# Kernel tuning notes

Hardware: AMD Instinct MI355X
Metric: run time of the kernel (lower is better)

## Reference

```python
"""Two-layer interleaved hybrid decoder trunk (causal).

Layer i uses token mixer (i mod 2): mixer 0 = grouped S5 diagonal complex state-space layer
(ZOH discretisation, associative scan over positions, Re(C.state) + D*u, GELU + full GLU);
mixer 1 = sliding-window (128) grouped-query attention with rotary positions and learned
per-head attention sinks, computed in banded 128-query blocks. Every mixer and every SwiGLU
channel mixer is wrapped in sandwich RMSNorm (pre-norm on the input, post-norm on the output,
post-norm output added to the residual).

Inputs: x (BATCH, SEQ, D_MODEL) float32, positions (BATCH, SEQ) int32, plus weights.
Output: (BATCH, SEQ, D_MODEL).
"""
import math
import jax, jax.numpy as jnp
from jax import lax

D_MODEL = 4096
BATCH = 4
SEQ = 4096
DEPTH = 2

N_MIXERS = 2
N_S5_LAYERS = (DEPTH + 1) // 2
N_ATTN_LAYERS = DEPTH // 2

S5_GROUP = 16
S5_GROUPS = D_MODEL // S5_GROUP
S5_STATE = 64
DT_MIN = 1e-3
DT_MAX = 1e-1

HEAD_DIM = 64
N_Q_HEADS = D_MODEL // HEAD_DIM
N_KV_HEADS = 8
Q_PER_KV = N_Q_HEADS // N_KV_HEADS
WINDOW = 128
BLOCK = 128
ROPE_THETA = 10000.0
Q_WIDTH = N_Q_HEADS * HEAD_DIM
KV_WIDTH = N_KV_HEADS * HEAD_DIM

D_FF = -(-8 * D_MODEL // (3 * 256)) * 256

EPS = 1e-6


def rms_norm(x, g):
    xf = x.astype(jnp.float32)
    y = xf * lax.rsqrt(jnp.mean(xf * xf, axis=-1, keepdims=True) + EPS)
    return (y * g.astype(jnp.float32)).astype(x.dtype)


def s5_mixer(h, lam_re, lam_im, log_step, b_re, b_im, c_re, c_im, d_skip,
             w_out1, b_out1, w_out2, b_out2):
    f32 = jnp.float32
    bsz, seq, _ = h.shape
    hf = h.astype(f32)
    u = hf.reshape(bsz, seq, S5_GROUPS, S5_GROUP).astype(jnp.complex64)
    lam = lax.complex(lam_re.astype(f32), lam_im.astype(f32))
    step = jnp.exp(log_step.astype(f32))[:, None]
    lam_bar = jnp.exp(lam * step)
    b = lax.complex(b_re.astype(f32), b_im.astype(f32))
    b_bar = ((lam_bar - 1.0) / lam)[..., None] * b
    bu = jnp.einsum('gpc,blgc->blgp', b_bar, u)
    a = jnp.broadcast_to(lam_bar, bu.shape)

    def combine(left, right):
        a_l, b_l = left
        a_r, b_r = right
        return a_r * a_l, a_r * b_l + b_r

    _, states = lax.associative_scan(combine, (a, bu), axis=1)
    c = lax.complex(c_re.astype(f32), c_im.astype(f32))
    y = jnp.einsum('gcp,blgp->blgc', c, states).real.reshape(bsz, seq, D_MODEL)
    y = y + d_skip.astype(f32) * hf
    g = jax.nn.gelu(y).astype(h.dtype)
    return (g @ w_out1 + b_out1) * jax.nn.sigmoid(g @ w_out2 + b_out2)


def rope(x, positions):
    half = HEAD_DIM // 2
    inv_freq = jnp.power(ROPE_THETA, -jnp.arange(half, dtype=jnp.float32) / half)
    ang = positions.astype(jnp.float32)[..., None] * inv_freq
    cos = jnp.cos(ang)[:, :, None, :]
    sin = jnp.sin(ang)[:, :, None, :]
    xf = x.astype(jnp.float32)
    x1, x2 = xf[..., :half], xf[..., half:]
    return jnp.concatenate([x1 * cos - x2 * sin, x2 * cos + x1 * sin], axis=-1).astype(x.dtype)


def swa_mixer(h, positions, w_qkv, b_qkv, w_o, b_o, sinks):
    bsz, seq, _ = h.shape
    nblk = seq // BLOCK
    qkv = h @ w_qkv + b_qkv
    q, k, v = jnp.split(qkv, [Q_WIDTH, Q_WIDTH + KV_WIDTH], axis=-1)
    q = rope(q.reshape(bsz, seq, N_Q_HEADS, HEAD_DIM), positions)
    k = rope(k.reshape(bsz, seq, N_KV_HEADS, HEAD_DIM), positions)
    v = v.reshape(bsz, seq, N_KV_HEADS, HEAD_DIM)
    qb = q.reshape(bsz, nblk, BLOCK, N_KV_HEADS, Q_PER_KV, HEAD_DIM)

    def band(t):
        tb = t.reshape(bsz, nblk, BLOCK, N_KV_HEADS, HEAD_DIM)
        prev = jnp.pad(tb[:, :-1], ((0, 0), (1, 0), (0, 0), (0, 0), (0, 0)))
        return jnp.concatenate([prev, tb], axis=2)

    kb, vb = band(k), band(v)
    scores = jnp.einsum('bnqkgd,bnskd->bnkgqs', qb, kb).astype(jnp.float32) * (HEAD_DIM ** -0.5)
    qi = jnp.arange(BLOCK)[:, None]
    si = jnp.arange(2 * BLOCK)[None, :]
    diff = BLOCK + qi - si
    band_ok = (diff >= 0) & (diff < WINDOW)
    blk = jnp.arange(nblk)[:, None, None]
    in_seq = (blk * BLOCK - BLOCK + si[None]) >= 0
    mask = band_ok[None] & in_seq
    scores = jnp.where(mask[None, :, None, None], scores, -jnp.inf)
    sink = jnp.broadcast_to(
        sinks.astype(jnp.float32).reshape(1, 1, N_KV_HEADS, Q_PER_KV, 1, 1),
        scores.shape[:-1] + (1,))
    probs = jax.nn.softmax(jnp.concatenate([scores, sink], axis=-1), axis=-1)[..., :-1]
    out = jnp.einsum('bnkgqs,bnskd->bnqkgd', probs.astype(v.dtype), vb)
    out = out.reshape(bsz, seq, Q_WIDTH)
    return out @ w_o + b_o


def swiglu(h, w_gate, w_up, w_down):
    return (jax.nn.silu(h @ w_gate) * (h @ w_up)) @ w_down


def setup_inputs(seed: int = 0) -> dict:
    key = jax.random.key(seed)
    ks = jax.random.split(key, 32)
    f32 = jnp.float32

    def nrm(k, shape, scale):
        return jax.random.normal(k, shape, f32) * scale

    x = jax.random.normal(ks[0], (BATCH, SEQ, D_MODEL), f32)
    offsets = jax.random.randint(ks[1], (BATCH, 1), 0, 1024, dtype=jnp.int32)
    positions = (offsets + jnp.arange(SEQ, dtype=jnp.int32)[None, :]).astype(jnp.int32)

    norm_pre_mix = 1.0 + nrm(ks[2], (DEPTH, D_MODEL), 0.02)
    norm_post_mix = 1.0 + nrm(ks[3], (DEPTH, D_MODEL), 0.02)
    norm_pre_ffn = 1.0 + nrm(ks[4], (DEPTH, D_MODEL), 0.02)
    norm_post_ffn = 1.0 + nrm(ks[5], (DEPTH, D_MODEL), 0.02)

    ns = N_S5_LAYERS
    n_idx = jnp.arange(S5_STATE, dtype=f32)
    s5_lam_re = -0.5 + nrm(ks[6], (ns, S5_GROUPS, S5_STATE), 0.01)
    s5_lam_im = math.pi * n_idx + nrm(ks[7], (ns, S5_GROUPS, S5_STATE), 0.01)
    s5_log_step = jax.random.uniform(ks[8], (ns, S5_GROUPS), f32,
                                     math.log(DT_MIN), math.log(DT_MAX))
    s5_b_re = nrm(ks[9], (ns, S5_GROUPS, S5_STATE, S5_GROUP), (2 * S5_GROUP) ** -0.5)
    s5_b_im = nrm(ks[10], (ns, S5_GROUPS, S5_STATE, S5_GROUP), (2 * S5_GROUP) ** -0.5)
    s5_c_re = nrm(ks[11], (ns, S5_GROUPS, S5_GROUP, S5_STATE), (2 * S5_STATE) ** -0.5)
    s5_c_im = nrm(ks[12], (ns, S5_GROUPS, S5_GROUP, S5_STATE), (2 * S5_STATE) ** -0.5)
    s5_d = nrm(ks[13], (ns, D_MODEL), 1.0)
    s5_w_out1 = nrm(ks[14], (ns, D_MODEL, D_MODEL), D_MODEL ** -0.5)
    s5_b_out1 = nrm(ks[15], (ns, D_MODEL), 0.01)
    s5_w_out2 = nrm(ks[16], (ns, D_MODEL, D_MODEL), D_MODEL ** -0.5)
    s5_b_out2 = nrm(ks[17], (ns, D_MODEL), 0.01)

    na = N_ATTN_LAYERS
    attn_w_qkv = nrm(ks[18], (na, D_MODEL, Q_WIDTH + 2 * KV_WIDTH), D_MODEL ** -0.5)
    attn_b_qkv = nrm(ks[19], (na, Q_WIDTH + 2 * KV_WIDTH), 0.01)
    attn_w_o = nrm(ks[20], (na, Q_WIDTH, D_MODEL), Q_WIDTH ** -0.5)
    attn_b_o = nrm(ks[21], (na, D_MODEL), 0.01)
    attn_sinks = nrm(ks[22], (na, N_Q_HEADS), 0.5)

    ffn_w_gate = nrm(ks[23], (DEPTH, D_MODEL, D_FF), D_MODEL ** -0.5)
    ffn_w_up = nrm(ks[24], (DEPTH, D_MODEL, D_FF), D_MODEL ** -0.5)
    ffn_w_down = nrm(ks[25], (DEPTH, D_FF, D_MODEL), D_FF ** -0.5)

    return {
        "x": x, "positions": positions,
        "norm_pre_mix": norm_pre_mix, "norm_post_mix": norm_post_mix,
        "norm_pre_ffn": norm_pre_ffn, "norm_post_ffn": norm_post_ffn,
        "s5_lam_re": s5_lam_re, "s5_lam_im": s5_lam_im, "s5_log_step": s5_log_step,
        "s5_b_re": s5_b_re, "s5_b_im": s5_b_im, "s5_c_re": s5_c_re, "s5_c_im": s5_c_im,
        "s5_d": s5_d, "s5_w_out1": s5_w_out1, "s5_b_out1": s5_b_out1,
        "s5_w_out2": s5_w_out2, "s5_b_out2": s5_b_out2,
        "attn_w_qkv": attn_w_qkv, "attn_b_qkv": attn_b_qkv,
        "attn_w_o": attn_w_o, "attn_b_o": attn_b_o, "attn_sinks": attn_sinks,
        "ffn_w_gate": ffn_w_gate, "ffn_w_up": ffn_w_up, "ffn_w_down": ffn_w_down,
    }


def reference(x, positions, norm_pre_mix, norm_post_mix, norm_pre_ffn, norm_post_ffn,
              s5_lam_re, s5_lam_im, s5_log_step, s5_b_re, s5_b_im, s5_c_re, s5_c_im,
              s5_d, s5_w_out1, s5_b_out1, s5_w_out2, s5_b_out2,
              attn_w_qkv, attn_b_qkv, attn_w_o, attn_b_o, attn_sinks,
              ffn_w_gate, ffn_w_up, ffn_w_down):
    h = x
    for i in range(DEPTH):
        j = i // N_MIXERS
        hn = rms_norm(h, norm_pre_mix[i])
        if i % N_MIXERS == 0:
            m = s5_mixer(hn, s5_lam_re[j], s5_lam_im[j], s5_log_step[j],
                         s5_b_re[j], s5_b_im[j], s5_c_re[j], s5_c_im[j], s5_d[j],
                         s5_w_out1[j], s5_b_out1[j], s5_w_out2[j], s5_b_out2[j])
        else:
            m = swa_mixer(hn, positions, attn_w_qkv[j], attn_b_qkv[j],
                          attn_w_o[j], attn_b_o[j], attn_sinks[j])
        h = h + rms_norm(m, norm_post_mix[i])
        f = swiglu(rms_norm(h, norm_pre_ffn[i]), ffn_w_gate[i], ffn_w_up[i], ffn_w_down[i])
        h = h + rms_norm(f, norm_post_ffn[i])
    return h
```

## Files before the change

kernel.hip:

```cpp
#include <hip/hip_runtime.h>
#include <cstdio>
#include <cstdint>

namespace pg8 {
#define PG8_LAS __attribute__((address_space(3)))
typedef unsigned short bf16_t;
typedef short bf16x8 __attribute__((ext_vector_type(8)));
typedef float f32x4 __attribute__((ext_vector_type(4)));
typedef unsigned u32x4 __attribute__((ext_vector_type(4)));
constexpr int BM = 256, BK = 64, HALF = 128, HTB = HALF * BK * 2, STAGE_BYTES = 8 * HTB, NXCD = 8, WGM = 8;

__host__ __device__ __forceinline__ int lds_byte(int r, int c) { const int st = (r >> 4) * 2 + (c >> 5), rr = r & 15, cc = c & 31, ob = rr * 64 + cc * 2; return st * 1024 + (ob ^ (((ob >> 9) & 1) << 5)); }
__host__ __device__ __forceinline__ void stage_rc(int b, int& R, int& C) { const int st = b / 1024, sb = b % 1024, swz = sb ^ (((sb >> 9) & 1) << 5); R = (st >> 1) * 16 + swz / 64; C = (st & 1) * 32 + (swz % 64) / 2; }
__host__ __device__ __forceinline__ int perm32(int rho) { const int n = rho >> 4, i = rho & 15; return 8 * (i >> 2) + 4 * n + (i & 3); }

struct Unit { int pm, pn; };
struct Gemm { const bf16_t* A; const bf16_t* Bt; int M, N, K; };

struct StaticOrder {
    int nM, nN, nwg, G, c;
    __host__ __device__ void init(int M, int N, int G_, int c_) { nM = M / BM; nN = N / BM; nwg = nM * nN; G = G_; c = c_; }
    __host__ __device__ bool next(int i, Unit& u) const {
        const long L = (long)i * G + c; if (L >= nwg) return false;
        int wgid = (int)L; { const int q = nwg / NXCD, r = nwg % NXCD, xcd = wgid % NXCD, off = wgid / NXCD; wgid = (xcd < r ? xcd * (q + 1) : r * (q + 1) + (xcd - r) * q) + off; }
// ... 218 lines not shown
#undef PG8_SA
#undef PG8_SB
#undef PG8_STAGE
#undef PG8_LDA
#undef PG8_LDB
#undef PG8_MMA
#undef PG8_WAIT_V
#undef PG8_WAIT_L
#undef PG8_BAR
#undef PG8_SCHED
}
}

constexpr int NWAVES = 8;
constexpr int D = 4096, NB = 4, SEQ = 4096, M = NB * SEQ, FF = 11008;
constexpr int NGLU = 2 * D, NUP = 2 * FF, NQKV = 5120;
constexpr int S5G = 256, S5P = 64, S5C = 16;
constexpr float EPS = 1e-6f;

constexpr size_t MiB = 1u << 20;
constexpr size_t WS_CTL = 0, CTL_ZERO_BYTES = 1 * MiB;
constexpr size_t WS_RS = 1 * MiB;
constexpr size_t WS_WGLU = 2 * MiB, WS_WUP0 = 66 * MiB, WS_WDN0 = 238 * MiB, WS_WQKV = 324 * MiB, WS_WO = 364 * MiB, WS_WUP1 = 396 * MiB, WS_WDN1 = 568 * MiB;
constexpr size_t WS_HB = 654 * MiB, WS_GA = 782 * MiB, WS_MB = 910 * MiB, WS_ACT = 1038 * MiB, WS_END = 1382 * MiB;
constexpr size_t WS_Q = WS_ACT, WS_K = WS_ACT + 128 * MiB, WS_V = WS_ACT + 144 * MiB;
constexpr int CW_BAR = 4096;

constexpr int RING_OFF = 0, RING_BYTES = 131072;
constexpr int LDSCTL_OFF = RING_BYTES, MISC_OFF = LDSCTL_OFF + 320;
constexpr int LDS_BYTES = 147456;

#define GAS __attribute__((address_space(1)))
#define LAS __attribute__((address_space(3)))
typedef unsigned short bf16;
typedef unsigned v4u __attribute__((ext_vector_type(4)));
typedef unsigned v2u __attribute__((ext_vector_type(2)));
typedef float f32x4 __attribute__((ext_vector_type(4)));
typedef float f32x16 __attribute__((ext_vector_type(16)));
typedef short bf16x8 __attribute__((ext_vector_type(8)));
using bf16x2 = __attribute__((ext_vector_type(2))) __bf16;
typedef GAS unsigned gu32;
#define LDS_WAIT() asm volatile("s_waitcnt lgkmcnt(0)" ::: "memory")
#define VM_WAIT() asm volatile("s_waitcnt vmcnt(0)" ::: "memory")
__device__ __forceinline__ unsigned pk2(float lo, float hi) { return pg8::cvt_pk_bf16(lo, hi); }
__device__ __forceinline__ float bf_lo(unsigned w) { return __uint_as_float(w << 16); }
__device__ __forceinline__ float bf_hi(unsigned w) { return __uint_as_float(w & 0xffff0000u); }

#define XB_TMO      128
#define XB_XCNT(j)  (256  + 64 * (j))
#define XB_XSUB(j)  (1280 + 64 * (j))
#define XB_XGEN(j)  (2304 + 64 * (j))
#define XB_TOP      3328
#define XB_TOPGEN   3392
#define XCD_BAR_WORDS 3456
#define XB_SPIN_CAP (1u << 18)

__device__ __forceinline__ unsigned xb_ld(unsigned* p)              { return __hip_atomic_load(p, __ATOMIC_RELAXED, __HIP_MEMORY_SCOPE_AGENT); }
__device__ __forceinline__ unsigned xb_add(unsigned* p, unsigned v) { return __hip_atomic_fetch_add(p, v, __ATOMIC_RELAXED, __HIP_MEMORY_SCOPE_AGENT); }
__device__ __forceinline__ unsigned xb_xcc_id() { return (unsigned)__builtin_amdgcn_s_getreg((3 << 11) | 20) & 0xFu; }
#define XB_SPIN(cond, bar) do { unsigned _sp = 0; while (cond) { __builtin_amdgcn_s_sleep(1); \
    if ((++_sp & 255u) == 0u) { if (xb_ld(&(bar)[XB_TMO])) break; if (_sp > XB_SPIN_CAP) { atomicAdd(&(bar)[XB_TMO], 1u); break; } } } } while (0)

struct XcdBarrier {
    unsigned* bar; unsigned x;
    volatile LAS unsigned* st;
};
__device__ __forceinline__ XcdBarrier xcd_barrier_post(unsigned* bar, volatile LAS unsigned* st) {
    XcdBarrier b; b.bar = bar; b.x = xb_xcc_id(); b.st = st;
    if (threadIdx.x == 0) (void)xb_add(&bar[XB_XCNT(b.x)], 1u);
    return b;
}
__device__ __forceinline__ void xcd_barrier_complete(unsigned* bar, unsigned x, unsigned& nloc, unsigned& nx) {
    const unsigned G = gridDim.x * gridDim.y * gridDim.z;
    unsigned sum, cnt, mine, sp = 0u;
    for (;;) {
        sum = 0u; cnt = 0u; mine = 0u;
#pragma unroll
        for (unsigned j = 0; j < 16; ++j) { const unsigned c = xb_ld(&bar[XB_XCNT(j)]); sum += c; cnt += (c > 0u) ? 1u : 0u; mine = (j == x) ? c : mine; }
        if (sum == G) break;
        __builtin_amdgcn_s_sleep(1);
        if ((++sp & 255u) == 0u) { if (xb_ld(&bar[XB_TMO])) break; if (sp > XB_SPIN_CAP) { atomicAdd(&bar[XB_TMO], 1u); break; } }
    }
    nloc = mine > 0u ? mine : 1u; nx = cnt > 0u ? cnt : 1u;
}
__device__ __forceinline__ void xcd_barrier(const XcdBarrier& b) {
    asm volatile("s_waitcnt vmcnt(0)" ::: "memory");
    __syncthreads();
    if (threadIdx.x == 0) {
        unsigned* bar = b.bar;
        __builtin_amdgcn_s_waitcnt(0);
        unsigned nloc = b.st[0], nx = b.st[1];
        if (nloc == 0u) { xcd_barrier_complete(bar, b.x, nloc, nx); b.st[0] = nloc; b.st[1] = nx; }
        const unsigned old = xb_add(&bar[XB_XSUB(b.x)], 1u);
        const unsigned gen = old / nloc;
        if (old + 1u == (gen + 1u) * nloc) {
            __builtin_amdgcn_fence(__ATOMIC_RELEASE, "agent");
            asm volatile("s_waitcnt vmcnt(0)" ::: "memory");
            const unsigned og = xb_add(&bar[XB_TOP], 1u);
            const unsigned tg = og / nx;
            if (og + 1u == (tg + 1u) * nx) xb_add(&bar[XB_TOPGEN], 1u);
            else XB_SPIN(xb_ld(&bar[XB_TOPGEN]) == tg, bar);
            __builtin_amdgcn_fence(__ATOMIC_ACQUIRE, "agent");
            xb_add(&bar[XB_XGEN(b.x)], 1u);
            asm volatile("s_waitcnt vmcnt(0)" ::: "memory");
        } else {
            XB_SPIN(xb_ld(&bar[XB_XGEN(b.x)]) == gen, bar);
            __builtin_amdgcn_fence(__ATOMIC_ACQUIRE, "agent");
            asm volatile("s_waitcnt vmcnt(0)" ::: "memory");
        }
    }
    __syncthreads();
}

struct Frame {
    LAS unsigned char* lds;
    int tid, lane, wave;
    int vcu, G;
};
__device__ __forceinline__ float wave_sum(float v) {
#pragma unroll
    for (int o = 1; o < 64; o <<= 1) v += __shfl_xor(v, o);
    return v;
}

__device__ __forceinline__ void p0_item(const float* __restrict__ W, int K, int N, bf16* __restrict__ WT, int drow0, const float* __restrict__ gain, LAS float* scr, int k0, int n0, int lane) {
#pragma unroll 8
    for (int i = 0; i < 32; ++i) { const int kk = 2 * i + (lane >> 5); scr[kk * 33 + (lane & 31)] = W[(size_t)(k0 + kk) * N + n0 + (lane & 31)]; }
    LDS_WAIT(); asm volatile("" ::: "memory");
    const int c = lane & 7;
    float gk[8];
#pragma unroll
    for (int e = 0; e < 8; ++e) gk[e] = gain ? gain[k0 + 8 * c + e] : 1.0f;
#pragma unroll
    for (int j = 0; j < 4; ++j) { const int n = (lane >> 3) + 8 * j; const LAS float* s = scr + (8 * c) * 33 + n;
        v4u o; o.x = pk2(s[0 * 33] * gk[0], s[1 * 33] * gk[1]); o.y = pk2(s[2 * 33] * gk[2], s[3 * 33] * gk[3]); o.z = pk2(s[4 * 33] * gk[4], s[5 * 33] * gk[5]); o.w = pk2(s[6 * 33] * gk[6], s[7 * 33] * gk[7]);
        *(GAS v4u*)(WT + (size_t)(drow0 + n) * K + k0 + 8 * c) = o; }
    LDS_WAIT(); asm volatile("" ::: "memory");
}
__device__ __forceinline__ int map_pair(int n0, int bj) { return 256 * (n0 >> 7) + 128 * bj + (n0 & 127); }
__device__ __forceinline__ int map_qkv(int n0) { const int head = n0 >> 6, bj = (n0 >> 5) & 1; return 256 * (head >> 2) + 128 * bj + 32 * (head & 3); }

struct Args { const void* in[26]; float* out; unsigned char* ws; };

__device__ __forceinline__ void p0_prologue(Frame& F, const Args& A) {
    LAS float* scr = (LAS float*)(F.lds + RING_OFF + F.wave * 16384);
    const int gw = F.vcu * NWAVES + F.wave, NGW = F.G * NWAVES;
    unsigned char* ws = A.ws;
    constexpr int I_SQ = (D / 64) * (D / 32);
    constexpr int I_UP = (D / 64) * (FF / 32);
    constexpr int I_DN = (FF / 64) * (D / 32);
    constexpr int I_QKV = (D / 64) * (NQKV / 32);
    constexpr int NITEMS = 2 * I_SQ + 2 * (2 * I_UP + I_DN) + I_QKV + I_SQ;
    const float* npm = (const float*)A.in[2];
    const float* npf = (const float*)A.in[4];
    for (int it = gw; it < NITEMS; it += NGW) {
        int r = it;
        if (r < 2 * I_SQ) { const int bj = r >= I_SQ; r -= bj * I_SQ; const int nblk = D / 32, kb = r / nblk, nb = r % nblk;
            p0_item((const float*)A.in[bj ? 16 : 14], D, D, (bf16*)(ws + WS_WGLU), map_pair(32 * nb, bj), nullptr, scr, 64 * kb, 32 * nb, F.lane); continue; }
        r -= 2 * I_SQ;
        bool done = false;
#pragma unroll
        for (int l = 0; l < 2; ++l) {
            if (done) break;
            if (r < 2 * I_UP) { const int bj = r >= I_UP; r -= bj * I_UP; const int nblk = FF / 32, kb = r / nblk, nb = r % nblk;
                p0_item((const float*)A.in[bj ? 24 : 23] + (size_t)l * D * FF, D, FF, (bf16*)(ws + (l ? WS_WUP1 : WS_WUP0)), map_pair(32 * nb, bj), npf + l * D, scr, 64 * kb, 32 * nb, F.lane); done = true; break; }
            r -= 2 * I_UP;
            if (r < I_DN) { const int nblk = D / 32, kb = r / nblk, nb = r % nblk;
                p0_item((const float*)A.in[25] + (size_t)l * FF * D, FF, D, (bf16*)(ws + (l ? WS_WDN1 : WS_WDN0)), 32 * nb, nullptr, scr, 64 * kb, 32 * nb, F.lane); done = true; break; }
            r -= I_DN;
        }
        if (done) continue;
        if (r < I_QKV) { const int nblk = NQKV / 32, kb = r / nblk, nb = r % nblk;
            p0_item((const float*)A.in[18], D, NQKV, (bf16*)(ws + WS_WQKV), map_qkv(32 * nb), npm + D, scr, 64 * kb, 32 * nb, F.lane); continue; }
        r -= I_QKV;
        { const int nblk = D / 32, kb = r / nblk, nb = r % nblk;
            p0_item((const float*)A.in[20], D, D, (bf16*)(ws + WS_WO), 32 * nb, nullptr, scr, 64 * kb, 32 * nb, F.lane); }
    }
    const float* x = (const float*)A.in[0]; float* rs0 = (float*)(ws + WS_RS);
    for (int m = gw; m < M; m += NGW) {
        const GAS f32x4* xr = (const GAS f32x4*)(x + (size_t)m * D) + F.lane; float s = 0.f;
#pragma unroll
        for (int j = 0; j < 16; ++j) { const f32x4 v = xr[64 * j]; s += (v.x * v.x + v.y * v.y) + (v.z * v.z + v.w * v.w); }
        s = wave_sum(s);
        if (F.lane == 0) rs0[m] = 1.0f / sqrtf(s * (1.0f / D) + EPS);
    }
}

__device__ __forceinline__ bf16x8 pack8(const f32x4 a, const f32x4 b) {
    v4u w; w.x = pk2(a.x, a.y); w.y = pk2(a.z, a.w); w.z = pk2(b.x, b.y); w.w = pk2(b.z, b.w); return __builtin_bit_cast(bf16x8, w);
}
__device__ __forceinline__ float gelu_tanh(float y) {
    const float z = 0.7978845608028654f * (y + 0.044715f * y * y * y);
    return y * __builtin_amdgcn_rcpf(1.0f + __builtin_amdgcn_exp2f(-2.0f * 1.4426950408889634f * z));
}
__device__ __forceinline__ void s5_phase(Frame& F, const Args& A) {
    const float* x = (const float*)A.in[0]; const float* rs0 = (const float*)(A.ws + WS_RS); const float* gain = (const float*)A.in[2];
    const float* lam_re = (const float*)A.in[6]; const float* lam_im = (const float*)A.in[7]; const float* log_step = (const float*)A.in[8];
    const float* b_re = (const float*)A.in[9]; const float* b_im = (const float*)A.in[10]; const float* c_re = (const float*)A.in[11]; const float* c_im = (const float*)A.in[12];
    const float* dsk = (const float*)A.in[13]; bf16* G = (bf16*)(A.ws + WS_GA);
    const int lane = F.lane;
    LAS unsigned char* wl = F.lds + RING_OFF + F.wave * 20480;
    LAS float* U = (LAS float*)wl;
    LAS unsigned char* Sim = wl + 10240;
    const int n = lane & 31, h = lane >> 5;
    const int cc = lane & 15, kq = lane >> 4;
    for (int item = F.vcu + F.G * F.wave; item < 2 * S5G; item += F.G * NWAVES) {
        const int g = item & (S5G - 1), bp = item >> 8;
        const float stp = expf(log_step[g]);
        float lr[2], li[2]; bf16x8 Bf[4];
#pragma unroll
        for (int q = 0; q < 2; ++q) { const int p = n + 32 * q;
            const float are = lam_re[g * S5P + p], aim = lam_im[g * S5P + p];
            const float e = expf(are * stp); float sn, cs; sincosf(aim * stp, &sn, &cs);
            lr[q] = e * cs; li[q] = e * sn;
            const float nr = lr[q] - 1.0f, ni = li[q], den = 1.0f / (are * are + aim * aim);
            const float cr = (nr * are + ni * aim) * den, ci = (ni * are - nr * aim) * den;
            const float* brp = b_re + ((size_t)(g * S5P + p) * S5C + 8 * h); const float* bip = b_im + ((size_t)(g * S5P + p) * S5C + 8 * h);
            const f32x4 br0 = *(const f32x4*)brp, br1 = *(const f32x4*)(brp + 4), bi0 = *(const f32x4*)bip, bi1 = *(const f32x4*)(bip + 4);
            Bf[2 * q] = pack8(cr * br0 - ci * bi0, cr * br1 - ci * bi1);
            Bf[2 * q + 1] = pack8(cr * bi0 + ci * br0, cr * bi1 + ci * br1); }
        bf16x8 Cf[4];
#pragma unroll
        for (int ks = 0; ks < 4; ++ks) { const size_t o = (size_t)(g * S5C + cc) * S5P + 16 * ks + 4 * kq;
            const f32x4 cr4 = *(const f32x4*)(c_re + o), ci4 = *(const f32x4*)(c_im + o);
            v4u w; w.x = pk2(cr4.x, -ci4.x); w.y = pk2(cr4.y, -ci4.y); w.z = pk2(cr4.z, -ci4.z); w.w = pk2(cr4.w, -ci4.w); Cf[ks] = __builtin_bit_cast(bf16x8, w); }
        const f32x4 d4 = *(const f32x4*)(dsk + g * S5C + 4 * kq);
        const f32x4 gq = *(const f32x4*)(gain + g * S5C + 4 * (lane & 3));
        float sr[2] = {0.f, 0.f}, si[2] = {0.f, 0.f};
        f32x4 xv[8]; float rv[8];
#define S5_ISSUE(L0) do { _Pragma("unroll") for (int i = 0; i < 8; ++i) { const int row = i * 16 + (lane >> 2); const int grow = (2 * bp + (row >> 6)) * SEQ + (L0) + (row & 63); \
            xv[i] = *(const f32x4*)(x + (size_t)grow * D + g * S5C + 4 * (lane & 3)); rv[i] = rs0[grow]; } } while (0)
        S5_ISSUE(0);
        for (int L0 = 0; L0 < SEQ; L0 += 64) {
#pragma unroll
            for (int i = 0; i < 8; ++i) { const int row = i * 16 + (lane >> 2); *(LAS f32x4*)(U + row * 20 + 4 * (lane & 3)) = xv[i] * rv[i] * gq; }
            if (L0 + 64 < SEQ) S5_ISSUE(L0 + 64);
#pragma unroll 1
            for (int st = 0; st < 4; ++st) {
                const LAS float* up = U + (((n >> 2) & 1) * 64 + 16 * st + (n & 3) + 4 * (n >> 3)) * 20 + 8 * h;
                const bf16x8 Af = pack8(*(const LAS f32x4*)up, *(const LAS f32x4*)(up + 4));
                f32x16 acc[4];
#pragma unroll
                for (int nb = 0; nb < 4; ++nb) { f32x16 z;
#pragma unroll
                    for (int r = 0; r < 16; ++r) z[r] = 0.f;
                    acc[nb] = __builtin_amdgcn_mfma_f32_32x32x16_bf16(Af, Bf[nb], z, 0, 0, 0); }
#pragma unroll
                for (int r = 0; r < 16; ++r)
#pragma unroll
                    for (int q = 0; q < 2; ++q) {
                        const float nr = fmaf(lr[q], sr[q], fmaf(-li[q], si[q], acc[2 * q][r]));
                        const float ni = fmaf(lr[q], si[q], fmaf(li[q], sr[q], acc[2 * q + 1][r]));
                        sr[q] = nr; si[q] = ni;
                        *(LAS unsigned*)(Sim + (16 * h + r) * 288 + 4 * (n + 32 * q)) = pk2(nr, ni);
                    }
#pragma unroll
                for (int hb = 0; hb < 2; ++hb) {
                    f32x4 y = {0.f, 0.f, 0.f, 0.f};
#pragma unroll
                    for (int ks = 0; ks < 4; ++ks) { const bf16x8 sb = *(const LAS bf16x8*)(Sim + (16 * hb + cc) * 288 + (32 * ks + 8 * kq) * 2);
                        y = __builtin_amdgcn_mfma_f32_16x16x32_bf16(Cf[ks], sb, y, 0, 0, 0); }
                    const f32x4 u4 = *(const LAS f32x4*)(U + (hb * 64 + 16 * st + cc) * 20 + 4 * kq);
                    const f32x4 v = y + d4 * u4;
                    v2u w; w.x = pk2(gelu_tanh(v.x), gelu_tanh(v.y)); w.y = pk2(gelu_tanh(v.z), gelu_tanh(v.w));
                    *(GAS v2u*)(G + (size_t)((2 * bp + hb) * SEQ + L0 + 16 * st + cc) * D + g * S5C + 4 * kq) = w;
                }
            }
        }
#undef S5_ISSUE
    }
}

template <bool LAST>
__device__ __forceinline__ void resid_phase(Frame& F, const bf16* __restrict__ mb, const float* hprev, float* hout, bf16* __restrict__ hb, float* __restrict__ rs_out, const float* __restrict__ gain) {
    const int gw = F.vcu * NWAVES + F.wave, NGW = F.G * NWAVES, lane = F.lane;
    f32x4 gv[8][2];
#pragma unroll
    for (int j = 0; j < 8; ++j) { gv[j][0] = *(const f32x4*)(gain + j * 512 + lane * 8); gv[j][1] = *(const f32x4*)(gain + j * 512 + lane * 8 + 4); }
    for (int m = gw; m < M; m += NGW) {
        v4u mv[8]; f32x4 hv[8][2];
#pragma unroll
        for (int j = 0; j < 8; ++j) { mv[j] = *(const GAS v4u*)(mb + (size_t)m * D + j * 512 + lane * 8);
            hv[j][0] = *(const GAS f32x4*)(hprev + (size_t)m * D + j * 512 + lane * 8); hv[j][1] = *(const GAS f32x4*)(hprev + (size_t)m * D + j * 512 + lane * 8 + 4); }
        float s = 0.f;
#pragma unroll
        for (int j = 0; j < 8; ++j) { const float a0 = bf_lo(mv[j].x), a1 = bf_hi(mv[j].x), a2 = bf_lo(mv[j].y), a3 = bf_hi(mv[j].y), a4 = bf_lo(mv[j].z), a5 = bf_hi(mv[j].z), a6 = bf_lo(mv[j].w), a7 = bf_hi(mv[j].w);
            s += (a0 * a0 + a1 * a1) + (a2 * a2 + a3 * a3) + (a4 * a4 + a5 * a5) + (a6 * a6 + a7 * a7); }
        s = wave_sum(s);
        const float rm = 1.0f / sqrtf(s * (1.0f / D) + EPS);
        float s2 = 0.f;
#pragma unroll
        for (int j = 0; j < 8; ++j) {
            const f32x4 m0 = {bf_lo(mv[j].x), bf_hi(mv[j].x), bf_lo(mv[j].y), bf_hi(mv[j].y)}, m1 = {bf_lo(mv[j].z), bf_hi(mv[j].z), bf_lo(mv[j].w), bf_hi(mv[j].w)};
            const f32x4 h0 = hv[j][0] + m0 * rm * gv[j][0], h1 = hv[j][1] + m1 * rm * gv[j][1];
            s2 += (h0.x * h0.x + h0.y * h0.y) + (h0.z * h0.z + h0.w * h0.w) + (h1.x * h1.x + h1.y * h1.y) + (h1.z * h1.z + h1.w * h1.w);
            *(GAS f32x4*)(hout + (size_t)m * D + j * 512 + lane * 8) = h0; *(GAS f32x4*)(hout + (size_t)m * D + j * 512 + lane * 8 + 4) = h1;
            if (!LAST) { v4u o; o.x = pk2(h0.x, h0.y); o.y = pk2(h0.z, h0.w); o.z = pk2(h1.x, h1.y); o.w = pk2(h1.z, h1.w);
                *(GAS v4u*)(hb + (size_t)m * D + j * 512 + lane * 8) = o; }
        }
        if (!LAST) { s2 = wave_sum(s2); if (lane == 0) rs_out[m] = 1.0f / sqrtf(s2 * (1.0f / D) + EPS); }
    }
}

constexpr int ATT_KROW = 144, ATT_VROW = 272;
constexpr int ATT_KOFF = 0, ATT_VOFF = 256 * ATT_KROW;
__device__ __forceinline__ float dot2bf(unsigned a, unsigned b, float c) { return __builtin_amdgcn_fdot2_f32_bf16(__builtin_bit_cast(bf16x2, a), __builtin_bit_cast(bf16x2, b), c, false); }
__device__ __forceinline__ void attn_phase(Frame& F, const Args& A) {
    const bf16* Q = (const bf16*)(A.ws + WS_Q); const bf16* Kg = (const bf16*)(A.ws + WS_K); const bf16* Vg = (const bf16*)(A.ws + WS_V); bf16* O = (bf16*)(A.ws + WS_GA);
    const float* sinks = (const float*)A.in[22];
    LAS unsigned char* Ks = F.lds + RING_OFF + ATT_KOFF; LAS unsigned char* Vs = F.lds + RING_OFF + ATT_VOFF;
    const int tid = F.tid;
    for (int unit = F.vcu; unit < NB * 8 * 32; unit += F.G) {
        const int b = unit >> 8, kvh = (unit >> 5) & 7, qblk = unit & 31;
        const int key0 = 128 * (qblk - 1);
        __syncthreads();
#pragma unroll
        for (int i = 0; i < 4; ++i) { const int t = tid + 512 * i, kr = t >> 3, c = t & 7; const int ks = key0 + kr;
            v4u v = {0u, 0u, 0u, 0u}; if (ks >= 0) v = *(const GAS v4u*)(Kg + (size_t)(b * SEQ + ks) * 512 + kvh * 64 + 8 * c);
            *(LAS v4u*)(Ks + kr * ATT_KROW + 16 * c) = v; }
#pragma unroll
        for (int i = 0; i < 2; ++i) { const int t = tid + 512 * i, kp = t >> 3, c = t & 7; const int ks = key0 + 2 * kp;
            v4u va = {0u, 0u, 0u, 0u}, vb = {0u, 0u, 0u, 0u};
            if (ks >= 0) { va = *(const GAS v4u*)(Vg + (size_t)(b * SEQ + ks) * 512 + kvh * 64 + 8 * c); vb = *(const GAS v4u*)(Vg + (size_t)(b * SEQ + ks + 1) * 512 + kvh * 64 + 8 * c); }
            v4u w0, w1;
            w0.x = (va.x & 0xffffu) | (vb.x << 16); w0.y = (va.x >> 16) | (vb.x & 0xffff0000u); w0.z = (va.y & 0xffffu) | (vb.y << 16); w0.w = (va.y >> 16) | (vb.y & 0xffff0000u);
            w1.x = (va.z & 0xffffu) | (vb.z << 16); w1.y = (va.z >> 16) | (vb.z & 0xffff0000u); w1.z = (va.w & 0xffffu) | (vb.w << 16); w1.w = (va.w >> 16) | (vb.w & 0xffff0000u);
            *(LAS v4u*)(Vs + kp * ATT_VROW + 32 * c) = w0; *(LAS v4u*)(Vs + kp * ATT_VROW + 32 * c + 16) = w1; }
        __syncthreads();
        const int qi = tid & 127, hp = tid >> 7;
        const size_t qrow = (size_t)(b * SEQ + 128 * qblk + qi);
#pragma unroll 1
        for (int hh = 0; hh < 2; ++hh) {
            const int head = kvh * 8 + 2 * hp + hh;
            unsigned qw[32];
#pragma unroll
            for (int c = 0; c < 8; ++c) { const v4u v = *(const GAS v4u*)(Q + qrow * D + head * 64 + 8 * c); qw[4 * c] = v.x; qw[4 * c + 1] = v.y; qw[4 * c + 2] = v.z; qw[4 * c + 3] = v.w; }
            float o[64];
#pragma unroll
            for (int d = 0; d < 64; ++d) o[d] = 0.f;
            float mx = sinks[head], l = 1.0f;
            const int kp0 = (qi + 1) >> 1;
#pragma unroll 1
            for (int it = 0; it < 65; ++it) {
                const int kp = kp0 + it; const int kpc = kp < 127 ? kp : 127;
                const int ka = 2 * kp, kb = 2 * kp + 1;
                const bool va = (ka >= qi + 1) && (ka <= qi + 128) && (key0 + ka >= 0), vb = (kb >= qi + 1) && (kb <= qi + 128) && (key0 + kb >= 0);
                float sa = 0.f, sb = 0.f;
                const LAS unsigned char* kra = Ks + (2 * kpc) * ATT_KROW; const LAS unsigned char* krb = kra + ATT_KROW;
#pragma unroll
                for (int c = 0; c < 8; ++c) { const v4u x = *(const LAS v4u*)(kra + 16 * c), y = *(const LAS v4u*)(krb + 16 * c);
                    sa = dot2bf(x.x, qw[4 * c], sa); sa = dot2bf(x.y, qw[4 * c + 1], sa); sa = dot2bf(x.z, qw[4 * c + 2], sa); sa = dot2bf(x.w, qw[4 * c + 3], sa);
                    sb = dot2bf(y.x, qw[4 * c], sb); sb = dot2bf(y.y, qw[4 * c + 1], sb); sb = dot2bf(y.z, qw[4 * c + 2], sb); sb = dot2bf(y.w, qw[4 * c + 3], sb); }
                sa = va ? sa * 0.125f : -1e30f; sb = vb ? sb * 0.125f : -1e30f;
                const float gm = fmaxf(sa, sb);
                if (gm > mx) { const float al = __expf(mx - gm); l *= al;
#pragma unroll
                    for (int d = 0; d < 64; ++d) o[d] *= al;
                    mx = gm; }
                const float pa = va ? __expf(sa - mx) : 0.f, pb = vb ? __expf(sb - mx) : 0.f;
                l += pa + pb;
                const unsigned pp = pk2(pa, pb);
                const LAS unsigned char* vr = Vs + kpc * ATT_VROW;
#pragma unroll
                for (int c = 0; c < 16; ++c) { const v4u v = *(const LAS v4u*)(vr + 16 * c);
                    o[4 * c] = dot2bf(pp, v.x, o[4 * c]); o[4 * c + 1] = dot2bf(pp, v.y, o[4 * c + 1]); o[4 * c + 2] = dot2bf(pp, v.z, o[4 * c + 2]); o[4 * c + 3] = dot2bf(pp, v.w, o[4 * c + 3]); }
            }
            const float inv = 1.0f / l;
#pragma unroll
            for (int c = 0; c < 8; ++c) { v4u w; w.x = pk2(o[8 * c] * inv, o[8 * c + 1] * inv); w.y = pk2(o[8 * c + 2] * inv, o[8 * c + 3] * inv); w.z = pk2(o[8 * c + 4] * inv, o[8 * c + 5] * inv); w.w = pk2(o[8 * c + 6] * inv, o[8 * c + 7] * inv);
                *(GAS v4u*)(O + qrow * D + head * 64 + 8 * c) = w; }
        }
    }
    __syncthreads();
}

__global__ void __launch_bounds__(NWAVES * 64, 2) fwd(Args args) {
    extern __shared__ __attribute__((aligned(16))) unsigned char lds[];
    Frame F;
    F.lds = (LAS unsigned char*)lds;
    F.tid = threadIdx.x; F.lane = F.tid & 63; F.wave = __builtin_amdgcn_readfirstlane(F.tid >> 6);
    F.G = gridDim.x; { const int bx = blockIdx.x; F.vcu = (F.G % 8 == 0) ? (bx % 8) * (F.G / 8) + bx / 8 : bx; }
    unsigned char* ws = args.ws;
    for (int u = F.tid; u < (LDS_BYTES - LDSCTL_OFF) / 4; u += NWAVES * 64) ((LAS unsigned*)(F.lds + LDSCTL_OFF))[u] = 0u;
    __syncthreads();
    XcdBarrier bar = xcd_barrier_post((unsigned*)(ws + WS_CTL) + CW_BAR, (volatile LAS unsigned*)(F.lds + MISC_OFF) + 8);
    float* rs = (float*)(ws + WS_RS);
    const float* x = (const float*)args.in[0];
    bf16* HB = (bf16*)(ws + WS_HB); bf16* GA = (bf16*)(ws + WS_GA); bf16* MB = (bf16*)(ws + WS_MB); bf16* ACT = (bf16*)(ws + WS_ACT);
    const float* n_post_mix = (const float*)args.in[3]; const float* n_post_ffn = (const float*)args.in[5];

    p0_prologue(F, args); xcd_barrier(bar);
    s5_phase(F, args); xcd_barrier(bar);
    { pg8::Gemm g{GA, (const bf16*)(ws + WS_WGLU), M, NGLU, D}; pg8::StaticOrder S; S.init(M, NGLU, F.G, (int)blockIdx.x);
      pg8::EpiGlu E{MB, D, (const float*)args.in[15], (const float*)args.in[17]};
      pg8::gemm_phase<pg8::EpiGlu, pg8::StaticOrder, true, true>(F.lds + RING_OFF, g, S, E); }
    xcd_barrier(bar);
    resid_phase<false>(F, MB, x, args.out, HB, rs + M, n_post_mix); xcd_barrier(bar);

#define FFN_PHASES(layer) do { \
        { pg8::Gemm g{HB, (const bf16*)(ws + (layer ? WS_WUP1 : WS_WUP0)), M, NUP, D}; pg8::StaticOrder S; S.init(M, NUP, F.G, (int)blockIdx.x); \
          pg8::EpiSwiglu E{ACT, FF, rs + (layer ? 3 : 1) * M}; \
          pg8::gemm_phase<pg8::EpiSwiglu, pg8::StaticOrder, true, true>(F.lds + RING_OFF, g, S, E); } \
        xcd_barrier(bar); \
        { pg8::Gemm g{ACT, (const bf16*)(ws + (layer ? WS_WDN1 : WS_WDN0)), M, D, FF}; pg8::StaticOrder S; S.init(M, D, F.G, (int)blockIdx.x); \
          pg8::EpiPlain E{MB, D, nullptr}; \
          pg8::gemm_phase<pg8::EpiPlain, pg8::StaticOrder, true, true>(F.lds + RING_OFF, g, S, E); } \
        xcd_barrier(bar); } while (0)
    FFN_PHASES(0);
    resid_phase<false>(F, MB, args.out, args.out, HB, rs + 2 * M, n_post_ffn); xcd_barrier(bar);
            { pg8::Gemm g{HB, (const bf16*)(ws + WS_WQKV), M, NQKV, D}; pg8::StaticOrder S; S.init(M, NQKV, F.G, (int)blockIdx.x);
              pg8::EpiQkv E{(bf16*)(ws + WS_Q), (bf16*)(ws + WS_K), (bf16*)(ws + WS_V), rs + 2 * M, (const float*)args.in[19], (const int*)args.in[1]};
              pg8::gemm_phase<pg8::EpiQkv, pg8::StaticOrder, true, true>(F.lds + RING_OFF, g, S, E); }
            xcd_barrier(bar);
            attn_phase(F, args); xcd_barrier(bar);
            { pg8::Gemm g{GA, (const bf16*)(ws + WS_WO), M, D, D}; pg8::StaticOrder S; S.init(M, D, F.G, (int)blockIdx.x);
              pg8::EpiPlain E{MB, D, (const float*)args.in[21]};
              pg8::gemm_phase<pg8::EpiPlain, pg8::StaticOrder, true, true>(F.lds + RING_OFF, g, S, E); }
            xcd_barrier(bar);
            resid_phase<false>(F, MB, args.out, args.out, HB, rs + 3 * M, n_post_mix + D); xcd_barrier(bar);
    FFN_PHASES(1);
    resid_phase<true>(F, MB, args.out, args.out, HB, rs, n_post_ffn + D);
}
extern "C" void kernel_launch(void* const* d_in, const int* in_sizes, int n_in, void* d_out, int out_size, void* d_ws, size_t ws_size, hipStream_t stream) {
    static int grid = 0;
    if (grid == 0) {
        if (n_in != 26 || in_sizes[0] != M * D || out_size != M * D || ws_size < WS_END) { fprintf(stderr, "kernel_launch: unexpected shapes (n_in %d, in0 %d, out %d, ws %zu); nothing launched\n", n_in, n_in > 0 ? in_sizes[0] : -1, out_size, ws_size); grid = -1; return; }
        int dev = 0, cus = 0, per_cu = 0;
        if (hipGetDevice(&dev) != hipSuccess || hipDeviceGetAttribute(&cus, hipDeviceAttributeMultiprocessorCount, dev) != hipSuccess) { grid = -1; return; }
        if (hipFuncSetAttribute((const void*)fwd, hipFuncAttributeMaxDynamicSharedMemorySize, LDS_BYTES) != hipSuccess) { fprintf(stderr, "kernel_launch: hipFuncSetAttribute failed\n"); grid = -1; return; }
        if (hipOccupancyMaxActiveBlocksPerMultiprocessor(&per_cu, (const void*)fwd, NWAVES * 64, LDS_BYTES) != hipSuccess || per_cu < 1)
            fprintf(stderr, "kernel_launch: note: occupancy query reports %d workgroups per CU\n", per_cu);
        (void)hipGetLastError();
        grid = cus;
    }
    if (grid < 0) return;
    if (hipMemsetAsync((char*)d_ws + WS_CTL, 0, CTL_ZERO_BYTES, stream) != hipSuccess) { fprintf(stderr, "kernel_launch: hipMemsetAsync failed\n"); return; }
    Args a{};
    for (int i = 0; i < 26; ++i) a.in[i] = d_in[i];
    a.out = (float*)d_out; a.ws = (unsigned char*)d_ws;
    hipLaunchKernelGGL(fwd, dim3(grid), dim3(NWAVES * 64), LDS_BYTES, stream, a);
    const hipError_t le = hipPeekAtLastError();
    if (le != hipSuccess) fprintf(stderr, "kernel_launch: launch failed: %s\n", hipGetErrorName(le));
}
```

Baseline: 10.15 ms.

## Compute sliding-window attention with MFMA tiles and transposed V layout

Replaces the per-thread scalar dot2 attention loop (one query per thread with an online softmax) with per-wave 32x32x16 bf16 MFMA tiles. Each wave handles one head and 32-query slices, computes a 32x160 score band, applies the mask and a full softmax that includes the sink in exp2 space, then runs P·V through MFMA. V is now stored transposed and permuted in LDS so it can feed the MFMA operand directly. The goal is to move the attention FLOPs onto the matrix cores. In exchange it adds register pressure, scattered 4-byte LDS stores for the transpose, and some redundant compute on masked tiles.

```diff
diff --git a/kernel.hip b/kernel.hip
--- a/kernel.hip
+++ b/kernel.hip
@@ -544,14 +544,14 @@
     }
 }
 
-constexpr int ATT_KROW = 144, ATT_VROW = 272;
-constexpr int ATT_KOFF = 0, ATT_VOFF = 256 * ATT_KROW;
-__device__ __forceinline__ float dot2bf(unsigned a, unsigned b, float c) { return __builtin_amdgcn_fdot2_f32_bf16(__builtin_bit_cast(bf16x2, a), __builtin_bit_cast(bf16x2, b), c, false); }
+constexpr int AK_ROW = 144, AV_ROW = 528;
+constexpr int AK_OFF = 0, AV_OFF = 256 * AK_ROW;
 __device__ __forceinline__ void attn_phase(Frame& F, const Args& A) {
     const bf16* Q = (const bf16*)(A.ws + WS_Q); const bf16* Kg = (const bf16*)(A.ws + WS_K); const bf16* Vg = (const bf16*)(A.ws + WS_V); bf16* O = (bf16*)(A.ws + WS_GA);
     const float* sinks = (const float*)A.in[22];
-    LAS unsigned char* Ks = F.lds + RING_OFF + ATT_KOFF; LAS unsigned char* Vs = F.lds + RING_OFF + ATT_VOFF;
-    const int tid = F.tid;
+    LAS unsigned char* Ks = F.lds + RING_OFF + AK_OFF; LAS unsigned char* Vt = F.lds + RING_OFF + AV_OFF;
+    const int tid = F.tid, lane = F.lane, col = lane & 31, h = lane >> 5;
+    constexpr float SC = 0.125f * 1.4426950408889634f;
     for (int unit = F.vcu; unit < NB * 8 * 32; unit += F.G) {
         const int b = unit >> 8, kvh = (unit >> 5) & 7, qblk = unit & 31;
         const int key0 = 128 * (qblk - 1);
@@ -559,58 +559,68 @@
 #pragma unroll
         for (int i = 0; i < 4; ++i) { const int t = tid + 512 * i, kr = t >> 3, c = t & 7; const int ks = key0 + kr;
             v4u v = {0u, 0u, 0u, 0u}; if (ks >= 0) v = *(const GAS v4u*)(Kg + (size_t)(b * SEQ + ks) * 512 + kvh * 64 + 8 * c);
-            *(LAS v4u*)(Ks + kr * ATT_KROW + 16 * c) = v; }
-#pragma unroll
-        for (int i = 0; i < 2; ++i) { const int t = tid + 512 * i, kp = t >> 3, c = t & 7; const int ks = key0 + 2 * kp;
+            *(LAS v4u*)(Ks + kr * AK_ROW + 16 * c) = v; }
+#pragma unroll
+        for (int i = 0; i < 2; ++i) { const int t = tid + 512 * i, kp = t & 127, c = t >> 7; const int ka = 2 * kp, ks = key0 + ka;
             v4u va = {0u, 0u, 0u, 0u}, vb = {0u, 0u, 0u, 0u};
             if (ks >= 0) { va = *(const GAS v4u*)(Vg + (size_t)(b * SEQ + ks) * 512 + kvh * 64 + 8 * c); vb = *(const GAS v4u*)(Vg + (size_t)(b * SEQ + ks + 1) * 512 + kvh * 64 + 8 * c); }
-            v4u w0, w1;
-            w0.x = (va.x & 0xffffu) | (vb.x << 16); w0.y = (va.x >> 16) | (vb.x & 0xffff0000u); w0.z = (va.y & 0xffffu) | (vb.y << 16); w0.w = (va.y >> 16) | (vb.y & 0xffff0000u);
-            w1.x = (va.z & 0xffffu) | (vb.z << 16); w1.y = (va.z >> 16) | (vb.z & 0xffff0000u); w1.z = (va.w & 0xffffu) | (vb.w << 16); w1.w = (va.w >> 16) | (vb.w & 0xffff0000u);
-            *(LAS v4u*)(Vs + kp * ATT_VROW + 32 * c) = w0; *(LAS v4u*)(Vs + kp * ATT_VROW + 32 * c + 16) = w1; }
+            const int kap = ka & 15, pos = (ka & ~15) + 8 * ((kap >> 2) & 1) + 4 * (kap >> 3) + (kap & 3);
+            LAS unsigned char* dst = Vt + (8 * c) * AV_ROW + pos * 2;
+            *(LAS unsigned*)(dst + 0 * AV_ROW) = (va.x & 0xffffu) | (vb.x << 16); *(LAS unsigned*)(dst + 1 * AV_ROW) = (va.x >> 16) | (vb.x & 0xffff0000u);
+            *(LAS unsigned*)(dst + 2 * AV_ROW) = (va.y & 0xffffu) | (vb.y << 16); *(LAS unsigned*)(dst + 3 * AV_ROW) = (va.y >> 16) | (vb.y & 0xffff0000u);
+            *(LAS unsigned*)(dst + 4 * AV_ROW) = (va.z & 0xffffu) | (vb.z << 16); *(LAS unsigned*)(dst + 5 * AV_ROW) = (va.z >> 16) | (vb.z & 0xffff0000u);
+            *(LAS unsigned*)(dst + 6 * AV_ROW) = (va.w & 0xffffu) | (vb.w << 16); *(LAS unsigned*)(dst + 7 * AV_ROW) = (va.w >> 16) | (vb.w & 0xffff0000u); }
         __syncthreads();
-        const int qi = tid & 127, hp = tid >> 7;
-        const size_t qrow = (size_t)(b * SEQ + 128 * qblk + qi);
+        const int head = kvh * 8 + F.wave;
+        const float sink2 = sinks[head] * 1.4426950408889634f;
 #pragma unroll 1
-        for (int hh = 0; hh < 2; ++hh) {
-            const int head = kvh * 8 + 2 * hp + hh;
-            unsigned qw[32];
-#pragma unroll
-            for (int c = 0; c < 8; ++c) { const v4u v = *(const GAS v4u*)(Q + qrow * D + head * 64 + 8 * c); qw[4 * c] = v.x; qw[4 * c + 1] = v.y; qw[4 * c + 2] = v.z; qw[4 * c + 3] = v.w; }
-            float o[64];
-#pragma unroll
-            for (int d = 0; d < 64; ++d) o[d] = 0.f;
-            float mx = sinks[head], l = 1.0f;
-            const int kp0 = (qi + 1) >> 1;
-#pragma unroll 1
-            for (int it = 0; it < 65; ++it) {
-                const int kp = kp0 + it; const int kpc = kp < 127 ? kp : 127;
-                const int ka = 2 * kp, kb = 2 * kp + 1;
-                const bool va = (ka >= qi + 1) && (ka <= qi + 128) && (key0 + ka >= 0), vb = (kb >= qi + 1) && (kb <= qi + 128) && (key0 + kb >= 0);
-                float sa = 0.f, sb = 0.f;
-                const LAS unsigned char* kra = Ks + (2 * kpc) * ATT_KROW; const LAS unsigned char* krb = kra + ATT_KROW;
-#pragma unroll
-                for (int c = 0; c < 8; ++c) { const v4u x = *(const LAS v4u*)(kra + 16 * c), y = *(const LAS v4u*)(krb + 16 * c);
-                    sa = dot2bf(x.x, qw[4 * c], sa); sa = dot2bf(x.y, qw[4 * c + 1], sa); sa = dot2bf(x.z, qw[4 * c + 2], sa); sa = dot2bf(x.w, qw[4 * c + 3], sa);
-                    sb = dot2bf(y.x, qw[4 * c], sb); sb = dot2bf(y.y, qw[4 * c + 1], sb); sb = dot2bf(y.z, qw[4 * c + 2], sb); sb = dot2bf(y.w, qw[4 * c + 3], sb); }
-                sa = va ? sa * 0.125f : -1e30f; sb = vb ? sb * 0.125f : -1e30f;
-                const float gm = fmaxf(sa, sb);
-                if (gm > mx) { const float al = __expf(mx - gm); l *= al;
-#pragma unroll
-                    for (int d = 0; d < 64; ++d) o[d] *= al;
-                    mx = gm; }
-                const float pa = va ? __expf(sa - mx) : 0.f, pb = vb ? __expf(sb - mx) : 0.f;
-                l += pa + pb;
-                const unsigned pp = pk2(pa, pb);
-                const LAS unsigned char* vr = Vs + kpc * ATT_VROW;
-#pragma unroll
-                for (int c = 0; c < 16; ++c) { const v4u v = *(const LAS v4u*)(vr + 16 * c);
-                    o[4 * c] = dot2bf(pp, v.x, o[4 * c]); o[4 * c + 1] = dot2bf(pp, v.y, o[4 * c + 1]); o[4 * c + 2] = dot2bf(pp, v.z, o[4 * c + 2]); o[4 * c + 3] = dot2bf(pp, v.w, o[4 * c + 3]); }
+        for (int qs = 0; qs < 4; ++qs) {
+            const size_t qrow = (size_t)(b * SEQ + 128 * qblk + 32 * qs + col);
+            bf16x8 qf[4];
+#pragma unroll
+            for (int s4 = 0; s4 < 4; ++s4) qf[s4] = *(const GAS bf16x8*)(Q + qrow * D + head * 64 + 16 * s4 + 8 * h);
+            f32x16 sc[5];
+#pragma unroll
+            for (int t = 0; t < 5; ++t) {
+#pragma unroll
+                for (int r = 0; r < 16; ++r) sc[t][r] = 0.f;
+#pragma unroll
+                for (int s4 = 0; s4 < 4; ++s4) { const bf16x8 kf = *(const LAS bf16x8*)(Ks + (32 * (qs + t) + col) * AK_ROW + (16 * s4 + 8 * h) * 2);
+                    sc[t] = __builtin_amdgcn_mfma_f32_32x32x16_bf16(kf, qf[s4], sc[t], 0, 0, 0); }
             }
+            float mloc = -1e30f;
+#pragma unroll
+            for (int t = 0; t < 5; ++t) { const bool tile_ok = (qblk > 0) || (qs + t >= 4);
+#pragma unroll
+                for (int r = 0; r < 16; ++r) { const int row = (r & 3) + 8 * (r >> 2) + 4 * h;
+                    bool ok = tile_ok; if (t == 0) ok = ok && (row > col); if (t == 4) ok = ok && (row <= col);
+                    const float v = ok ? sc[t][r] * SC : -1e30f; sc[t][r] = v; mloc = fmaxf(mloc, v); } }
+            float m2 = fmaxf(mloc, __shfl_xor(mloc, 32)); m2 = fmaxf(m2, sink2);
+            float lloc = 0.f;
+#pragma unroll
+            for (int t = 0; t < 5; ++t)
+#pragma unroll
+                for (int r = 0; r < 16; ++r) { const float p = __builtin_amdgcn_exp2f(sc[t][r] - m2); sc[t][r] = p; lloc += p; }
+            const float l = lloc + __shfl_xor(lloc, 32) + __builtin_amdgcn_exp2f(sink2 - m2);
+            f32x16 o[2];
+#pragma unroll
+            for (int r = 0; r < 16; ++r) { o[0][r] = 0.f; o[1][r] = 0.f; }
+#pragma unroll
+            for (int t = 0; t < 5; ++t)
+#pragma unroll
+                for (int s2 = 0; s2 < 2; ++s2) {
+                    v4u pw; pw.x = pk2(sc[t][8 * s2 + 0], sc[t][8 * s2 + 1]); pw.y = pk2(sc[t][8 * s2 + 2], sc[t][8 * s2 + 3]); pw.z = pk2(sc[t][8 * s2 + 4], sc[t][8 * s2 + 5]); pw.w = pk2(sc[t][8 * s2 + 6], sc[t][8 * s2 + 7]);
+                    const bf16x8 pb = __builtin_bit_cast(bf16x8, pw);
+#pragma unroll
+                    for (int db = 0; db < 2; ++db) { const bf16x8 vf = *(const LAS bf16x8*)(Vt + (32 * db + col) * AV_ROW + (32 * (qs + t) + 16 * s2 + 8 * h) * 2);
+                        o[db] = __builtin_amdgcn_mfma_f32_32x32x16_bf16(vf, pb, o[db], 0, 0, 0); }
+                }
             const float inv = 1.0f / l;
 #pragma unroll
-            for (int c = 0; c < 8; ++c) { v4u w; w.x = pk2(o[8 * c] * inv, o[8 * c + 1] * inv); w.y = pk2(o[8 * c + 2] * inv, o[8 * c + 3] * inv); w.z = pk2(o[8 * c + 4] * inv, o[8 * c + 5] * inv); w.w = pk2(o[8 * c + 6] * inv, o[8 * c + 7] * inv);
-                *(GAS v4u*)(O + qrow * D + head * 64 + 8 * c) = w; }
+            for (int db = 0; db < 2; ++db)
+#pragma unroll
+                for (int g4 = 0; g4 < 4; ++g4) { v2u w; w.x = pk2(o[db][4 * g4] * inv, o[db][4 * g4 + 1] * inv); w.y = pk2(o[db][4 * g4 + 2] * inv, o[db][4 * g4 + 3] * inv);
+                    *(GAS v2u*)(O + qrow * D + head * 64 + 32 * db + 8 * g4 + 4 * h) = w; }
         }
     }
     __syncthreads();
```

Result: faster. 9.667 ms (-4.8%).
